# Optimization experiments

Hardware: AMD Instinct MI355X
Metric: run time of the kernel (lower is better)

The kernel has to match this reference:

```python
"""Hybrid decoder residual block with Hymba-style parallel head groups.

Each layer: RMSNorm -> ONE combined input projection whose columns are split
between an HGRN2 head group (gated linear recurrence with state expansion,
chunkwise form) and an RG-LRU head group (Griffin recurrent branch with a
width-4 causal depthwise conv). Group outputs are concatenated and passed
through ONE output projection, then a residual add. Next: RMSNorm -> gated MLP
with a width-3 causal depthwise conv between up-projection and activation ->
residual add. A final RMSNorm closes the trunk.

Input  x: (BATCH, SEQ, D_MODEL) float32
Output  : (BATCH, SEQ, D_MODEL)
"""
import jax, jax.numpy as jnp
from jax import lax
import numpy as np

D_MODEL = 4096
BATCH = 8
SEQ = 2048
DEPTH = 1

D_MIX = D_MODEL
HG_WIDTH = D_MIX // 2
HG_HEAD_DIM = 128
HG_HEADS = HG_WIDTH // HG_HEAD_DIM
HG_CHUNK = 64
LRU_WIDTH = D_MIX - HG_WIDTH
LRU_BLOCKS = 16
LRU_BLOCK_DIM = LRU_WIDTH // LRU_BLOCKS
LRU_CONV = 4
LRU_C = 8.0
D_FF = 256 * ((8 * D_MODEL // 3 + 255) // 256)
FFN_CONV = 3
EPS = 1e-6
IN_WIDTHS = (HG_WIDTH, HG_WIDTH, HG_WIDTH, HG_WIDTH, LRU_WIDTH, LRU_WIDTH)
IN_TOTAL = sum(IN_WIDTHS)
IN_SPLIT = tuple(int(v) for v in np.cumsum(IN_WIDTHS)[:-1])


def rmsnorm(x, w):
    x32 = x.astype(jnp.float32)
    y = x32 * lax.rsqrt(jnp.mean(x32 * x32, axis=-1, keepdims=True) + EPS)
    return (y * w.astype(jnp.float32)).astype(x.dtype)


def causal_dwconv(x, w, b):
    width = w.shape[0]
    seq = x.shape[1]
    xp = jnp.pad(x, ((0, 0), (width - 1, 0), (0, 0)))
    y = b + xp[:, 0:seq, :] * w[0]
    for j in range(1, width):
        y = y + xp[:, j:j + seq, :] * w[j]
    return y


def hgrn2_chunk_scan(q, k, v, g):
    bsz, seq, nh, dk = q.shape
    dv = v.shape[-1]
    n = seq // HG_CHUNK

    def to_chunks(t):
        return t.reshape(bsz, n, HG_CHUNK, nh, t.shape[-1]).transpose(1, 0, 3, 2, 4)

    causal = jnp.tril(jnp.ones((HG_CHUNK, HG_CHUNK), dtype=bool))[:, :, None]

    def step(state, inp):
        qc, kc, vc, gc = inp
        b = jnp.cumsum(gc, axis=2)
        o_inter = jnp.einsum('bhtk,bhkv->bhtv', qc * jnp.exp(b), state)
        diff = b[:, :, :, None, :] - b[:, :, None, :, :]
        decay = jnp.exp(jnp.where(causal, diff, -jnp.inf))
        scores = jnp.einsum('bhtk,bhtsk,bhsk->bhts', qc, decay, kc)
        o = o_inter + jnp.einsum('bhts,bhsv->bhtv', scores, vc)
        b_last = b[:, :, -1:, :]
        state = (jnp.exp(b_last[:, :, 0, :])[..., None] * state
                 + jnp.einsum('bhsk,bhsv->bhkv', kc * jnp.exp(b_last - b), vc))
        return state, o

    init = jnp.zeros((bsz, nh, dk, dv), jnp.float32)
    _, o = lax.scan(step, init, (to_chunks(q), to_chunks(k), to_chunks(v), to_chunks(g)))
    return o.transpose(1, 0, 3, 2, 4).reshape(bsz, seq, nh, dv)


def hgrn2_group(q_raw, f_raw, i_raw, g_raw, lb, norm_w):
    bsz, seq, _ = q_raw.shape
    q = jax.nn.silu(q_raw.astype(jnp.float32))
    f = lb + (1.0 - lb) * jax.nn.sigmoid(f_raw.astype(jnp.float32))
    k = 1.0 - f
    logf = jnp.log(f)
    v = i_raw.astype(jnp.float32)
    shp = (bsz, seq, HG_HEADS, HG_HEAD_DIM)
    o = hgrn2_chunk_scan(q.reshape(shp), k.reshape(shp), v.reshape(shp), logf.reshape(shp))
    o = rmsnorm(o, norm_w.reshape(HG_HEADS, HG_HEAD_DIM))
    return o.reshape(bsz, seq, HG_WIDTH) * jax.nn.silu(g_raw.astype(jnp.float32))


def _lin_combine(c1, c2):
    a1, b1 = c1
    a2, b2 = c2
    return a1 * a2, a2 * b1 + b2


def rglru_group(x_raw, y_raw, conv_w, conv_b, wa, ba, wx, bx, lam):
    bsz, seq, _ = x_raw.shape
    xb = causal_dwconv(x_raw, conv_w, conv_b).astype(jnp.float32)
    xblk = xb.reshape(bsz, seq, LRU_BLOCKS, LRU_BLOCK_DIM)
    r = jax.nn.sigmoid(jnp.einsum('bsnd,nde->bsne', xblk, wa).reshape(bsz, seq, LRU_WIDTH) + ba)
    i = jax.nn.sigmoid(jnp.einsum('bsnd,nde->bsne', xblk, wx).reshape(bsz, seq, LRU_WIDTH) + bx)
    log_a = -LRU_C * r * jax.nn.softplus(-lam.astype(jnp.float32))
    a = jnp.exp(log_a)
    mult = jnp.sqrt(-jnp.expm1(2.0 * log_a))
    mult = mult.at[:, 0].set(1.0)
    u = xb * i * mult
    _, h = lax.associative_scan(_lin_combine, (a, u), axis=1)
    return h * jax.nn.gelu(y_raw.astype(jnp.float32))


def setup_inputs(seed: int = 0) -> dict:
    key = jax.random.key(seed)
    ks = jax.random.split(key, 20)
    f32 = jnp.float32
    nrm = lambda k, shp, s: (jax.random.normal(k, shp, f32) * s)
    x = jax.random.normal(ks[0], (BATCH, SEQ, D_MODEL), f32)
    ln1_w = 1.0 + nrm(ks[1], (DEPTH, D_MODEL), 0.02)
    w_in = nrm(ks[2], (DEPTH, D_MODEL, IN_TOTAL), D_MODEL ** -0.5)
    lb_gamma = nrm(ks[3], (DEPTH + 1, HG_WIDTH), 0.5)
    hg_norm_w = 1.0 + nrm(ks[4], (DEPTH, HG_WIDTH), 0.02)
    lru_conv_w = nrm(ks[5], (DEPTH, LRU_CONV, LRU_WIDTH), LRU_CONV ** -0.5)
    lru_conv_b = nrm(ks[6], (DEPTH, LRU_WIDTH), 0.02)
    lru_wa = nrm(ks[7], (DEPTH, LRU_BLOCKS, LRU_BLOCK_DIM, LRU_BLOCK_DIM), LRU_BLOCK_DIM ** -0.5)
    lru_ba = nrm(ks[8], (DEPTH, LRU_WIDTH), 0.1)
    lru_wx = nrm(ks[9], (DEPTH, LRU_BLOCKS, LRU_BLOCK_DIM, LRU_BLOCK_DIM), LRU_BLOCK_DIM ** -0.5)
    lru_bx = nrm(ks[10], (DEPTH, LRU_WIDTH), 0.1)
    a_c = jax.random.uniform(ks[11], (DEPTH, LRU_WIDTH), f32, 0.9, 0.999)
    a0 = a_c ** (1.0 / LRU_C)
    lru_lambda = jnp.log(a0) - jnp.log1p(-a0)
    lru_norm_w = 1.0 + nrm(ks[12], (DEPTH, LRU_WIDTH), 0.02)
    w_out = nrm(ks[13], (DEPTH, D_MIX, D_MODEL), D_MIX ** -0.5)
    ln2_w = 1.0 + nrm(ks[14], (DEPTH, D_MODEL), 0.02)
    ffn_w_up = nrm(ks[15], (DEPTH, D_MODEL, 2 * D_FF), D_MODEL ** -0.5)
    ffn_conv_w = nrm(ks[16], (DEPTH, FFN_CONV, 2 * D_FF), FFN_CONV ** -0.5)
    ffn_conv_b = nrm(ks[17], (DEPTH, 2 * D_FF), 0.02)
    ffn_w_down = nrm(ks[18], (DEPTH, D_FF, D_MODEL), D_FF ** -0.5)
    final_norm_w = 1.0 + nrm(ks[19], (D_MODEL,), 0.02)
    return {'x': x, 'ln1_w': ln1_w, 'w_in': w_in, 'lb_gamma': lb_gamma,
            'hg_norm_w': hg_norm_w, 'lru_conv_w': lru_conv_w, 'lru_conv_b': lru_conv_b,
            'lru_wa': lru_wa, 'lru_ba': lru_ba, 'lru_wx': lru_wx, 'lru_bx': lru_bx,
            'lru_lambda': lru_lambda, 'lru_norm_w': lru_norm_w, 'w_out': w_out,
            'ln2_w': ln2_w, 'ffn_w_up': ffn_w_up, 'ffn_conv_w': ffn_conv_w,
            'ffn_conv_b': ffn_conv_b, 'ffn_w_down': ffn_w_down, 'final_norm_w': final_norm_w}


def reference(x, ln1_w, w_in, lb_gamma, hg_norm_w, lru_conv_w, lru_conv_b, lru_wa, lru_ba,
              lru_wx, lru_bx, lru_lambda, lru_norm_w, w_out, ln2_w, ffn_w_up, ffn_conv_w,
              ffn_conv_b, ffn_w_down, final_norm_w):
    lb_all = jnp.cumsum(jax.nn.softmax(lb_gamma.astype(jnp.float32), axis=0), axis=0)
    h = x
    for l in range(DEPTH):
        hn = rmsnorm(h, ln1_w[l])
        proj = jnp.einsum('bsd,de->bse', hn, w_in[l])
        q_r, f_r, i_r, g_r, x_r, y_r = jnp.split(proj, IN_SPLIT, axis=-1)
        o_hg = hgrn2_group(q_r, f_r, i_r, g_r, lb_all[l], hg_norm_w[l])
        o_lru = rglru_group(x_r, y_r, lru_conv_w[l], lru_conv_b[l], lru_wa[l], lru_ba[l],
                            lru_wx[l], lru_bx[l], lru_lambda[l])
        o_lru = rmsnorm(o_lru, lru_norm_w[l])
        mix = jnp.concatenate([o_hg, o_lru], axis=-1).astype(h.dtype)
        h = h + jnp.einsum('bse,ed->bsd', mix, w_out[l])
        hn = rmsnorm(h, ln2_w[l])
        up = jnp.einsum('bsd,df->bsf', hn, ffn_w_up[l])
        up = causal_dwconv(up, ffn_conv_w[l], ffn_conv_b[l])
        gate, val = jnp.split(up, [D_FF], axis=-1)
        h = h + jnp.einsum('bsf,fd->bsd', jax.nn.silu(gate) * val, ffn_w_down[l])
    return rmsnorm(h, final_norm_w)
```

## Files before the change

kernel.hip:

```cpp
#include <hip/hip_runtime.h>
#include <cstdio>
#include <cstdint>

#ifndef MK_N_LAUNCHES
#define MK_N_LAUNCHES 1
#endif

namespace pg8 {
#define PG8_LAS __attribute__((address_space(3)))
typedef unsigned short bf16_t;
typedef short bf16x8 __attribute__((ext_vector_type(8)));
typedef float f32x4 __attribute__((ext_vector_type(4)));
typedef unsigned u32x4 __attribute__((ext_vector_type(4)));
typedef unsigned u32x2 __attribute__((ext_vector_type(2)));
constexpr int BM = 256, BK = 64, HALF = 128, HTB = HALF * BK * 2, STAGE_BYTES = 8 * HTB, NXCD = 8, WGM = 8;

__host__ __device__ __forceinline__ int lds_byte(int r, int c) { const int st = (r >> 4) * 2 + (c >> 5), rr = r & 15, cc = c & 31, ob = rr * 64 + cc * 2; return st * 1024 + (ob ^ (((ob >> 9) & 1) << 5)); }
__host__ __device__ __forceinline__ void stage_rc(int b, int& R, int& C) { const int st = b / 1024, sb = b % 1024, swz = sb ^ (((sb >> 9) & 1) << 5); R = (st >> 1) * 16 + swz / 64; C = (st & 1) * 32 + (swz % 64) / 2; }
__host__ __device__ __forceinline__ int perm32(int rho) { const int n = rho >> 4, i = rho & 15; return 8 * (i >> 2) + 4 * n + (i & 3); }

struct Unit { int pm, pn; };
struct Gemm { const bf16_t* A; const bf16_t* Bt; int M, N, K; };

struct StaticOrder {
    int nM, nN, nwg, G, c;
    __host__ __device__ void init(int M, int N, int G_, int c_) { nM = M / BM; nN = N / BM; nwg = nM * nN; G = G_; c = c_; }
    __host__ __device__ bool next(int i, Unit& u) const {
        const long L = (long)i * G + c; if (L >= nwg) return false;
        int wgid = (int)L; { const int q = nwg / NXCD, r = nwg % NXCD, xcd = wgid % NXCD, off = wgid / NXCD; wgid = (xcd < r ? xcd * (q + 1) : r * (q + 1) + (xcd - r) * q) + off; }
        const int nig = WGM * nN, gid = wgid / nig, fm = gid * WGM, gsz = (nM - fm) < WGM ? (nM - fm) : WGM;
        u.pm = fm + ((wgid % nig) % gsz); u.pn = (wgid % nig) / gsz; return true;
    }
    __device__ __forceinline__ void a_ready(const Unit&) const {}
    __device__ __forceinline__ void done(const Unit&) const {}
};

// ... 2 lines not shown
struct DynTailOrder : StaticOrder {
    unsigned* counter; volatile PG8_LAS unsigned* slot; int nstatic, ntail;
    __device__ __forceinline__ void init2(int M, int N, int G_, int c_, unsigned* counter_, volatile PG8_LAS unsigned* slot_) { init(M, N, G_, c_); counter = counter_; slot = slot_; nstatic = nwg / G; ntail = nwg % G; }
    __device__ __forceinline__ bool next(int i, Unit& u) const {
        if (i < nstatic) return StaticOrder::next(i, u);
        if (i > nstatic || ntail == 0) return false;
        if (threadIdx.x == 0) { const unsigned t = __hip_atomic_fetch_add(counter, 1u, __ATOMIC_RELAXED, __HIP_MEMORY_SCOPE_AGENT); *slot = t; }
        asm volatile("s_waitcnt lgkmcnt(0)" ::: "memory"); __builtin_amdgcn_s_barrier(); asm volatile("" ::: "memory");
        const unsigned t = *slot;
        if (t >= (unsigned)ntail) return false;
        StaticOrder T = *this; T.c = (int)t;
        return T.StaticOrder::next(nstatic, u);
    }
};

template <class Epi, class Sched, bool ALIGN_EPI = false, bool SP2 = false, bool AROWPERM = false, bool MIDSCALE = false>
__device__ __forceinline__ void gemm_phase(PG8_LAS unsigned char* lds, const Gemm g, const Sched& S, const Epi& E, const PG8_LAS float* midtab = nullptr, int midpm0 = 0) {
    const int tid = threadIdx.x, wid = __builtin_amdgcn_readfirstlane(tid >> 6), lane = tid & 63, wr = wid >> 2, wc = wid & 3, fr = lane & 15, fq = lane >> 4;
    const int K = g.K, nt = K / BK;
    unsigned voffA[2], voffB[2];
#pragma unroll
    for (int i = 0; i < 2; ++i) { int R, C; stage_rc(tid * 16 + i * 8192, R, C); const int Rb = Epi::PERM ? ((R & ~31) + perm32(R & 31)) : R;
        const int Ra = AROWPERM ? (128 * (R >> 6) + (R & 63)) : R;
        voffA[i] = (unsigned)(Ra * K + C) * 2u; voffB[i] = (unsigned)(Rb * K + C) * 2u; }
    const size_t kstep = (size_t)(BK * 2);
    const size_t hstepB = (size_t)HALF * K * 2;
    const size_t hstepA = AROWPERM ? (size_t)64 * K * 2 : (size_t)HALF * K * 2;
    const size_t tstep = (size_t)BM * K * 2;
    const unsigned ldsw = (unsigned)wid * 1024u;
    const int aoff = lds_byte(wr * 64 + fr, fq * 8), boff = lds_byte(wc * 32 + fr, fq * 8);
#define PG8_SA(b, h) (((b) * 2 + (h)) * HTB)
#define PG8_SB(b, h) ((4 + (b) * 2 + (h)) * HTB)
#define PG8_STAGE(bufoff, gbase, voff) do { _Pragma("unroll") for (int _i = 0; _i < 2; ++_i) \
        __builtin_amdgcn_global_load_lds((const unsigned*)((const char*)(gbase) + (voff)[_i]), (PG8_LAS unsigned*)(lds + (bufoff) + ldsw + _i * 8192), 16, 0, 0); } while (0)
#define PG8_LDA(dst, b, h) do { _Pragma("unroll") for (int m = 0; m < 4; ++m) _Pragma("unroll") for (int k = 0; k < 2; ++k) dst[m][k] = *(const PG8_LAS bf16x8*)(lds + PG8_SA(b, h) + aoff + m * 2048 + k * 1024); } while (0)
#define PG8_LDB(dst, b, h) do { _Pragma("unroll") for (int n = 0; n < 2; ++n) _Pragma("unroll") for (int k = 0; k < 2; ++k) dst[n][k] = *(const PG8_LAS bf16x8*)(lds + PG8_SB(b, h) + boff + n * 2048 + k * 1024); } while (0)
#define PG8_MMA(ai, bj, At, Bt) do { __builtin_amdgcn_s_setprio(1); _Pragma("unroll") for (int m = 0; m < 4; ++m) _Pragma("unroll") for (int n = 0; n < 2; ++n) _Pragma("unroll") for (int k = 0; k < 2; ++k) \
        acc[ai][bj][m][n] = __builtin_amdgcn_mfma_f32_16x16x32_bf16(Bt[n][k], At[m][k], acc[ai][bj][m][n], 0, 0, 0); __builtin_amdgcn_s_setprio(0); } while (0)
#define PG8_WAIT_V(n) asm volatile("s_waitcnt vmcnt(" #n ")" ::: "memory")
#define PG8_WAIT_L(n) asm volatile("s_waitcnt lgkmcnt(" #n ")" ::: "memory")
#define PG8_BAR __builtin_amdgcn_s_barrier()
#define PG8_SCHED __builtin_amdgcn_sched_barrier(0)
    Unit cur, nxt; int ui = 0;
    if (!S.next(0, cur)) return;
    f32x4 acc[2][2][4][2];
#pragma unroll
    for (int a = 0; a < 2; ++a)
#pragma unroll
        for (int b = 0; b < 2; ++b)
#pragma unroll
            for (int m = 0; m < 4; ++m)
#pragma unroll
                for (int n = 0; n < 2; ++n) acc[a][b][m][n] = (f32x4){0.f, 0.f, 0.f, 0.f};
    bf16x8 At[4][2], B0[2][2], B1[2][2];
    const char* cA = (const char*)g.A + (size_t)cur.pm * tstep; const char* cB = (const char*)g.Bt + (size_t)cur.pn * tstep;
    S.a_ready(cur);
    if constexpr (SP2) {
        PG8_STAGE(PG8_SB(0, 0), cB, voffB); PG8_STAGE(PG8_SB(0, 1), cB + hstepB, voffB); PG8_STAGE(PG8_SA(0, 0), cA, voffA); PG8_STAGE(PG8_SA(0, 1), cA + hstepA, voffA);
        if (wr == 1) PG8_BAR;
        PG8_WAIT_V(2); PG8_BAR;
        PG8_STAGE(PG8_SB(1, 0), cB + kstep, voffB); PG8_STAGE(PG8_SA(1, 0), cA + kstep, voffA); PG8_STAGE(PG8_SB(1, 1), cB + hstepB + kstep, voffB);
        PG8_WAIT_V(6); PG8_BAR;
    } else {
        PG8_STAGE(PG8_SB(0, 0), cB, voffB); PG8_STAGE(PG8_SA(0, 0), cA, voffA); PG8_STAGE(PG8_SB(0, 1), cB + hstepB, voffB); PG8_STAGE(PG8_SA(0, 1), cA + hstepA, voffA);
        if (wr == 1) PG8_BAR;
        PG8_WAIT_V(4); PG8_BAR;
        PG8_STAGE(PG8_SB(1, 0), cB + kstep, voffB); PG8_STAGE(PG8_SA(1, 0), cA + kstep, voffA); PG8_STAGE(PG8_SB(1, 1), cB + hstepB + kstep, voffB);
        PG8_WAIT_V(6); PG8_BAR;
    }
    for (;;) {
        const bool has_next = S.next(ui + 1, nxt);
// ... 40 lines not shown
            PG8_STAGE(PG8_SB(1, 1), b3 + hstepB, voffB);
            PG8_WAIT_V(6); PG8_BAR; PG8_MMA(1, 1, At, B1); PG8_BAR;
            }
        }
        if constexpr (ALIGN_EPI) { if (wr == 0) PG8_BAR; }
        E(acc, cur, wr, wc, fr, fq); S.done(cur);
        if (!has_next) break;
#pragma unroll
        for (int a = 0; a < 2; ++a)
#pragma unroll
            for (int b = 0; b < 2; ++b)
#pragma unroll
                for (int m = 0; m < 4; ++m)
#pragma unroll
                    for (int n = 0; n < 2; ++n) acc[a][b][m][n] = (f32x4){0.f, 0.f, 0.f, 0.f};
        cur = nxt; cA = nA; cB = nB; ++ui;
        if constexpr (ALIGN_EPI) { if (wr == 1) PG8_BAR; }
    }
    PG8_WAIT_V(0);
    if constexpr (!ALIGN_EPI) { if (wr == 0) PG8_BAR; }
    PG8_BAR;
#undef PG8_SA
#undef PG8_SB
#undef PG8_STAGE
#undef PG8_LDA
#undef PG8_LDB
#undef PG8_MMA
#undef PG8_WAIT_V
#undef PG8_WAIT_L
#undef PG8_BAR
#undef PG8_SCHED
// ... 16 lines not shown

constexpr size_t MiB = 1u << 20;
constexpr size_t WS_CTL = 0, CTL_ZERO_BYTES = 1 * MiB;
constexpr size_t WS_WIN = 1 * MiB;
constexpr size_t WS_WOUT = WS_WIN + (size_t)NIN * D * 2;
constexpr size_t WS_WUP = WS_WOUT + (size_t)D * D * 2;
constexpr size_t WS_WDN = WS_WUP + (size_t)NUP * D * 2;
constexpr size_t WS_XN = WS_WDN + (size_t)D * DFF * 2;
constexpr size_t WS_PROJ = WS_XN + (size_t)M * D * 2;
constexpr size_t WS_ACT = WS_PROJ;
constexpr size_t WS_MIX = WS_PROJ + (size_t)M * NIN * 2;
constexpr size_t WS_SIDE = WS_MIX + (size_t)M * D * 2;
constexpr size_t WS_SSQL = WS_SIDE + (size_t)NSTRIP * 4 * NUP * 4;
constexpr size_t WS_SSQ2 = WS_SSQL + (size_t)16 * M * 4;
constexpr size_t WS_RSTG = WS_SSQ2 + (size_t)M * 64 * 4;
constexpr size_t WS_END = WS_RSTG + (size_t)M * 4;
constexpr int CW_TMO = 0, CW_CODE = 1, CW_BAR = 4096;

constexpr int RING_OFF = 0, RING_BYTES = 131072;
constexpr int LDSCTL_OFF = 143360, MISC_OFF = LDSCTL_OFF + 320;
constexpr int LDS_BYTES = 147456;

#define GAS __attribute__((address_space(1)))
#define LAS __attribute__((address_space(3)))
typedef unsigned short bf16;
typedef unsigned v4u __attribute__((ext_vector_type(4)));
typedef unsigned v2u __attribute__((ext_vector_type(2)));
typedef float f32x4 __attribute__((ext_vector_type(4)));
typedef float f32x2 __attribute__((ext_vector_type(2)));
typedef GAS unsigned gu32;
#define RLX_AGENT __ATOMIC_RELAXED, __HIP_MEMORY_SCOPE_AGENT
#define LDS_WAIT() asm volatile("s_waitcnt lgkmcnt(0)" ::: "memory")
#define VM_WAIT() asm volatile("s_waitcnt vmcnt(0)" ::: "memory")
__device__ __forceinline__ unsigned f2bf(float f) { unsigned u = __builtin_bit_cast(unsigned, f); return (u + 0x7fffu + ((u >> 16) & 1u)) >> 16; }
__device__ __forceinline__ unsigned pk2(float lo, float hi) { return f2bf(lo) | (f2bf(hi) << 16); }
typedef __bf16 bf16x2_t __attribute__((ext_vector_type(2)));
// ... 64 lines not shown
        }
    }
    __syncthreads();
}

struct Frame {
    LAS unsigned char* lds;
    volatile LAS unsigned* MISC;
    gu32* ctl;
    int tid, lane, wave;
    int vcu, G;
    const float* x; float* out;
    const float *ln1_w, *w_in, *lb_gamma, *hg_norm_w, *lru_conv_w, *lru_conv_b, *lru_wa, *lru_ba, *lru_wx, *lru_bx, *lru_lambda, *lru_norm_w, *w_out, *ln2_w, *w_up, *ffn_conv_w, *ffn_conv_b, *w_down, *final_norm_w;
    bf16 *Win_t, *Wout_t, *Wup_t, *Wdn_t;
    bf16 *XN, *PROJ, *MIX, *ACT;
    float *SIDE, *SSQL, *SSQ2, *RSTG;
};

__device__ __forceinline__ float wave_sum(float v) {
#pragma unroll
    for (int o = 1; o < 64; o <<= 1) v += __shfl_xor(v, o);
    return v;
}

__device__ __forceinline__ void p0_transpose_item(const float* W, int N, bf16* WT, int ldt, int dst_row, int k0, int n0, LAS float* scr, int lane, const float* kscale = nullptr, int kdst = -1) {
    if (kdst < 0) kdst = k0;
#pragma unroll 8
    for (int i = 0; i < 32; ++i) { const int kk = 2 * i + (lane >> 5); scr[kk * 33 + (lane & 31)] = __builtin_nontemporal_load(&W[(size_t)(k0 + kk) * N + n0 + (lane & 31)]); }
    LDS_WAIT(); asm volatile("" ::: "memory");
    const int c = lane & 7;
    f32x4 sc0 = (f32x4){1.f, 1.f, 1.f, 1.f}, sc1 = sc0;
// ... 40 lines not shown
            p0_transpose_item(F.w_up, NUP, F.Wup_t, D, drow, 64 * kb, n0, scr, F.lane, F.ln2_w); }
    }
}
__device__ __forceinline__ void p0_prologue(Frame& F) {
    const int gw = F.vcu * NWAVES + F.wave, NGW = F.G * NWAVES;
    p_convert_w<0>(F);
    for (int m = gw; m < M; m += NGW) rms_row_to_bf16(F.lane, F.x + (size_t)m * D, F.ln1_w, F.XN + (size_t)m * D);
}
__device__ __forceinline__ void p_convert_wdown(Frame& F, int rank, int nw) {
    LAS float* scr = (LAS float*)(F.lds + RING_OFF + F.wave * 16384);
    constexpr int I_DN = (DFF / 64) * (D / 32);
    for (int it = rank * NWAVES + F.wave; it < I_DN; it += nw * NWAVES) { const int nblk = D / 32, kb = it / nblk, nb = it % nblk;
        p0_transpose_item(F.w_down, D, F.Wdn_t, DFF, 32 * nb, 64 * kb, 32 * nb, scr, F.lane); }
}
struct EpiProj {
    static constexpr bool PERM = true;
    bf16* O; const float* lb_gamma;
    __device__ __forceinline__ void operator()(const pg8::f32x4 (&acc)[2][2][4][2], const pg8::Unit& u, int wr, int wc, int fr, int fq) const {
        const int row0 = u.pm * 256 + wr * 64 + fr, col0 = u.pn * 256 + wc * 32 + 8 * fq;
        const int grp = u.pn >> 3;
        float oml[2][8];
        if (grp == 1) {
#pragma unroll
            for (int bj = 0; bj < 2; ++bj)
#pragma unroll
                for (int j = 0; j < 8; ++j) { const int c = col0 + bj * 128 + j - HGW; oml[bj][j] = __builtin_amdgcn_rcpf(1.0f + fexp(lb_gamma[c] - lb_gamma[HGW + c])); }
        } else {
#pragma unroll
            for (int bj = 0; bj < 2; ++bj)
#pragma unroll
                for (int j = 0; j < 8; ++j) oml[bj][j] = 0.f;
// ... 9 lines not shown
                    if (grp == 0 || grp == 3) {
#pragma unroll
                        for (int j = 0; j < 8; ++j) v[j] = siluf_(v[j]);
                    } else if (grp == 1) {
#pragma unroll
                        for (int j = 0; j < 8; ++j) v[j] = oml[bj][j] * __builtin_amdgcn_rcpf(1.0f + fexp(v[j]));
                    } else if (grp == 5) {
#pragma unroll
                        for (int j = 0; j < 8; ++j) v[j] = gelu_tanh_(v[j]);
                    }
                    pg8::u32x4 w; w.x = pg8::cvt_pk_bf16(v[0], v[1]); w.y = pg8::cvt_pk_bf16(v[2], v[3]); w.z = pg8::cvt_pk_bf16(v[4], v[5]); w.w = pg8::cvt_pk_bf16(v[6], v[7]);
                    *(pg8::u32x4*)(rowp + bj * 128) = w; } }
    }
};
struct EpiRes2 {
    static constexpr bool PERM = true;
    const float* x; bf16* H; float* ssq;
    __device__ __forceinline__ void operator()(const pg8::f32x4 (&acc)[2][2][4][2], const pg8::Unit& u, int wr, int wc, int fr, int fq) const {
        const int row0 = u.pm * 256 + wr * 64 + fr, col0 = u.pn * 256 + wc * 32 + 8 * fq;
#pragma unroll
        for (int ai = 0; ai < 2; ++ai) {
            pg8::f32x4 r[4][2][2];
#pragma unroll
            for (int m = 0; m < 4; ++m) { const size_t off = (size_t)(row0 + ai * 128 + m * 16) * D + col0;
#pragma unroll
                for (int bj = 0; bj < 2; ++bj) { r[m][bj][0] = *(const pg8::f32x4*)(x + off + bj * 128); r[m][bj][1] = *(const pg8::f32x4*)(x + off + bj * 128 + 4); } }
#pragma unroll
            for (int m = 0; m < 4; ++m) { const int row = row0 + ai * 128 + m * 16; const size_t off = (size_t)row * D + col0; float ss = 0.f;
#pragma unroll
                for (int bj = 0; bj < 2; ++bj) { const pg8::f32x4 v0 = r[m][bj][0] + acc[ai][bj][m][0], v1 = r[m][bj][1] + acc[ai][bj][m][1];
                    ss += ((v0[0] * v0[0] + v0[1] * v0[1]) + (v0[2] * v0[2] + v0[3] * v0[3])) + ((v1[0] * v1[0] + v1[1] * v1[1]) + (v1[2] * v1[2] + v1[3] * v1[3]));
                    pg8::u32x4 w; w.x = pg8::cvt_pk_bf16(v0[0], v0[1]); w.y = pg8::cvt_pk_bf16(v0[2], v0[3]); w.z = pg8::cvt_pk_bf16(v1[0], v1[1]); w.w = pg8::cvt_pk_bf16(v1[2], v1[3]);
                    *(pg8::u32x4*)(H + off + bj * 128) = w; }
                ss += __shfl_xor(ss, 16); ss += __shfl_xor(ss, 32);
                if (fq == 0) ssq[(size_t)row * 64 + u.pn * 4 + wc] = ss; }
            asm volatile("" ::: "memory");
        }
    }
};
struct EpiRes4 {
    static constexpr bool PERM = true;
    bf16* H;
    __device__ __forceinline__ void operator()(const pg8::f32x4 (&acc)[2][2][4][2], const pg8::Unit& u, int wr, int wc, int fr, int fq) const {
        const int row0 = u.pm * 256 + wr * 64 + fr, col0 = u.pn * 256 + wc * 32 + 8 * fq;
#pragma unroll
        for (int ai = 0; ai < 2; ++ai) {
            pg8::u32x4 r[4][2];
#pragma unroll
            for (int m = 0; m < 4; ++m) { const size_t off = (size_t)(row0 + ai * 128 + m * 16) * D + col0;
#pragma unroll
                for (int bj = 0; bj < 2; ++bj) r[m][bj] = *(const pg8::u32x4*)(H + off + bj * 128); }
#pragma unroll
            for (int m = 0; m < 4; ++m) { const size_t off = (size_t)(row0 + ai * 128 + m * 16) * D + col0;
#pragma unroll
                for (int bj = 0; bj < 2; ++bj) { const pg8::u32x4 h = r[m][bj]; const pg8::f32x4 a0 = acc[ai][bj][m][0], a1 = acc[ai][bj][m][1];
                    pg8::u32x4 w; w.x = pg8::cvt_pk_bf16(bf_lo(h.x) + a0[0], bf_hi(h.x) + a0[1]); w.y = pg8::cvt_pk_bf16(bf_lo(h.y) + a0[2], bf_hi(h.y) + a0[3]);
                    w.z = pg8::cvt_pk_bf16(bf_lo(h.z) + a1[0], bf_hi(h.z) + a1[1]); w.w = pg8::cvt_pk_bf16(bf_lo(h.w) + a1[2], bf_hi(h.w) + a1[3]);
                    *(pg8::u32x4*)(H + off + bj * 128) = w; } }
            asm volatile("" ::: "memory");
        }
    }
};
template <int CTRL> __device__ __forceinline__ float dppf(float v) { return __builtin_bit_cast(float, __builtin_amdgcn_update_dpp(0, __builtin_bit_cast(int, v), CTRL, 0xf, 0xf, true)); }
template <int CTRL> __device__ __forceinline__ float dppr(float v) { return __builtin_bit_cast(float, __builtin_amdgcn_mov_dpp(__builtin_bit_cast(int, v), CTRL, 0xf, 0xf, false)); }
struct EpiUp {
    static constexpr bool PERM = true;
    bf16* ACT; float* SIDE; const float* cw; const float* cb; const LAS float* rst; int pm0; const float* rstg;
    __device__ __forceinline__ void operator()(const pg8::f32x4 (&acc)[2][2][4][2], const pg8::Unit& u, int wr, int wc, int fr, int fq) const {
        const int strip = u.pm * 2 + wr;
        const int gc0 = u.pn * 128 + wc * 32 + 8 * fq;
        float* side = SIDE + (size_t)strip * 4 * NUP;
        const bool l15 = (fr == 15), l14 = (fr >= 14);
        float rs[8];
#pragma unroll
        for (int g = 0; g < 8; ++g) rs[g] = ((unsigned)(u.pm - pm0) < 8u) ? rst[(u.pm - pm0) * 256 + wr * 128 + g * 16 + fr] : __hip_atomic_load(rstg + u.pm * 256 + wr * 128 + g * 16 + fr, __ATOMIC_RELAXED, __HIP_MEMORY_SCOPE_AGENT);
        unsigned pk[8][2];
#pragma unroll
        for (int n = 0; n < 2; ++n) {
            const int gc = gc0 + 4 * n;
            const pg8::f32x4 wg0 = *(const pg8::f32x4*)(cw + gc), wg1 = *(const pg8::f32x4*)(cw + NUP + gc), wg2 = *(const pg8::f32x4*)(cw + 2 * NUP + gc), bg = *(const pg8::f32x4*)(cb + gc);
            const pg8::f32x4 wv0 = *(const pg8::f32x4*)(cw + DFF + gc), wv1 = *(const pg8::f32x4*)(cw + NUP + DFF + gc), wv2 = *(const pg8::f32x4*)(cw + 2 * NUP + DFF + gc), bv = *(const pg8::f32x4*)(cb + DFF + gc);
            pg8::f32x4 PG = (pg8::f32x4){0.f, 0.f, 0.f, 0.f}, PV = PG;
#pragma unroll
            for (int g = 0; g < 8; ++g) {
                const pg8::f32x4 Gv = acc[g >> 2][0][g & 3][n] * rs[g], Vv = acc[g >> 2][1][g & 3][n] * rs[g];
                if (g == 0 && fr < 2) { *(pg8::f32x4*)(side + (size_t)fr * NUP + gc) = Gv; *(pg8::f32x4*)(side + (size_t)fr * NUP + DFF + gc) = Vv; }
                if (g == 7 && fr >= 14) { *(pg8::f32x4*)(side + (size_t)(fr - 12) * NUP + gc) = Gv; *(pg8::f32x4*)(side + (size_t)(fr - 12) * NUP + DFF + gc) = Vv; }
                float o[4];
#pragma unroll
                for (int j = 0; j < 4; ++j) {
                    const float g1 = dppr<0x121>(l15 ? PG[j] : Gv[j]), g2 = dppr<0x122>(l14 ? PG[j] : Gv[j]);
                    const float v1 = dppr<0x121>(l15 ? PV[j] : Vv[j]), v2 = dppr<0x122>(l14 ? PV[j] : Vv[j]);
                    const float cg = bg[j] + wg2[j] * Gv[j] + wg1[j] * g1 + wg0[j] * g2;
                    const float cv = bv[j] + wv2[j] * Vv[j] + wv1[j] * v1 + wv0[j] * v2;
                    o[j] = siluf_(cg) * cv;
                }
                pk[g][0] = (n == 0) ? pg8::cvt_pk_bf16(o[0], o[1]) : pk[g][0]; pk[g][1] = (n == 0) ? pg8::cvt_pk_bf16(o[2], o[3]) : pk[g][1];
                if (n == 1) { pg8::u32x4 w; w.x = pk[g][0]; w.y = pk[g][1]; w.z = pg8::cvt_pk_bf16(o[0], o[1]); w.w = pg8::cvt_pk_bf16(o[2], o[3]);
                    *(pg8::u32x4*)(ACT + (size_t)(strip * 128 + g * 16 + fr) * DFF + gc0) = w; }
                PG = Gv; PV = Vv;
            }
        }
    }
};

#define LBAR() do { asm volatile("s_waitcnt lgkmcnt(0)" ::: "memory"); __builtin_amdgcn_s_barrier(); asm volatile("" ::: "memory"); } while (0)
typedef short bf16x8_t __attribute__((ext_vector_type(8)));
__device__ __forceinline__ float row16_sum(float v) {
    v += __builtin_bit_cast(float, __builtin_amdgcn_update_dpp(0, __builtin_bit_cast(int, v), 0x128, 0xf, 0xf, false));
    v += __builtin_bit_cast(float, __builtin_amdgcn_update_dpp(0, __builtin_bit_cast(int, v), 0x124, 0xf, 0xf, false));
    v += __builtin_bit_cast(float, __builtin_amdgcn_update_dpp(0, __builtin_bit_cast(int, v), 0x122, 0xf, 0xf, false));
    v += __builtin_bit_cast(float, __builtin_amdgcn_update_dpp(0, __builtin_bit_cast(int, v), 0x121, 0xf, 0xf, false));
    return v;
}
__device__ __forceinline__ void hgrn_unit(Frame& F, int b, int h) {
    constexpr int QS = 0, KS = 16384, GS = 32768, KT = 49152, VT = 67584, TS = 144, PS = 86016, OS = 95232, OSS = 528, SEGS = 129024, DEC = 133120;
    LAS unsigned char* L = F.lds;
// ... 220 lines not shown
struct Args { const float* in[20]; float* out; unsigned char* ws; int ph_lo, ph_hi; };
__global__ void __launch_bounds__(NWAVES * 64, 2) fwd_kernel(Args args) {
    extern __shared__ __attribute__((aligned(16))) unsigned char lds[];
    Frame F;
    F.lds = (LAS unsigned char*)lds;
    F.MISC = (volatile LAS unsigned*)(F.lds + MISC_OFF);
    F.tid = threadIdx.x; F.lane = F.tid & 63; F.wave = __builtin_amdgcn_readfirstlane(F.tid >> 6);
    F.G = gridDim.x; { const int bx = blockIdx.x; F.vcu = (F.G % 8 == 0) ? (bx % 8) * (F.G / 8) + bx / 8 : bx; }
    unsigned char* ws = args.ws;
    F.ctl = (gu32*)(ws + WS_CTL);
    F.x = args.in[0]; F.ln1_w = args.in[1]; F.w_in = args.in[2]; F.lb_gamma = args.in[3]; F.hg_norm_w = args.in[4]; F.lru_conv_w = args.in[5]; F.lru_conv_b = args.in[6];
    F.lru_wa = args.in[7]; F.lru_ba = args.in[8]; F.lru_wx = args.in[9]; F.lru_bx = args.in[10]; F.lru_lambda = args.in[11]; F.lru_norm_w = args.in[12]; F.w_out = args.in[13];
    F.ln2_w = args.in[14]; F.w_up = args.in[15]; F.ffn_conv_w = args.in[16]; F.ffn_conv_b = args.in[17]; F.w_down = args.in[18]; F.final_norm_w = args.in[19]; F.out = args.out;
    F.Win_t = (bf16*)(ws + WS_WIN); F.Wout_t = (bf16*)(ws + WS_WOUT); F.Wup_t = (bf16*)(ws + WS_WUP); F.Wdn_t = (bf16*)(ws + WS_WDN);
    F.XN = (bf16*)(ws + WS_XN); F.PROJ = (bf16*)(ws + WS_PROJ); F.MIX = (bf16*)(ws + WS_MIX); F.ACT = (bf16*)(ws + WS_ACT);
    F.SIDE = (float*)(ws + WS_SIDE); F.SSQL = (float*)(ws + WS_SSQL); F.SSQ2 = (float*)(ws + WS_SSQ2); F.RSTG = (float*)(ws + WS_RSTG);
    for (int u = F.tid; u < (LDS_BYTES - LDSCTL_OFF) / 4; u += NWAVES * 64) ((LAS unsigned*)(F.lds + LDSCTL_OFF))[u] = 0u;
    __syncthreads();
    XcdBarrier bar; bar.bar = (unsigned*)(F.ctl + CW_BAR); bar.x = 0; bar.st = nullptr;
    if (MK_N_LAUNCHES == 1) bar = xcd_barrier_post((unsigned*)(F.ctl + CW_BAR), F.MISC + 8);
    const int lo = args.ph_lo, hi = args.ph_hi;
#define IN(k) (lo <= (k) && (k) < hi)
#define SEAM(k) do { if (IN(k) && IN((k) + 1)) xcd_barrier(bar); } while (0)
    const int gw = F.vcu * NWAVES + F.wave, NGW = F.G * NWAVES;

    if (IN(0)) { p0_prologue(F); } SEAM(0);
    if (IN(1)) { pg8::Gemm g{F.XN, F.Win_t, M, NIN, D}; pg8::StaticOrder S; S.init(M, NIN, F.G, (int)blockIdx.x);
        EpiProj E{F.PROJ, F.lb_gamma};
        pg8::gemm_phase<EpiProj, pg8::StaticOrder, PG8_ALIGN, PG8_SP2, false>(F.lds + RING_OFF, g, S, E); } SEAM(1);
    if (IN(2)) { const int half = F.G >> 1;
        if (F.vcu < half) { for (int u = F.vcu; u < 128; u += half) hgrn_unit(F, u >> 4, u & 15); }
        else { for (int u = F.vcu - half; u < 128; u += half) lru_unit(F, u >> 4, u & 15); }
        p_convert_w<1>(F); }
    if (IN(2) && IN(4)) xcd_barrier(bar);
    if (IN(4)) { LAS float* RSTL = (LAS float*)(F.lds + RING_BYTES); const int x8 = (int)(blockIdx.x & 7);
        for (int r = F.tid; r < 2048; r += NWAVES * 64) { const size_t row = (size_t)2048 * x8 + r; float sacc = 0.f;
#pragma unroll
            for (int q = 0; q < 16; ++q) sacc += F.SSQL[(size_t)q * M + row];
            RSTL[r] = __builtin_amdgcn_rsqf(sacc * (1.0f / LRUW) + EPS); }
        __syncthreads();
        pg8::Gemm g{F.MIX, F.Wout_t, M, D, D}; pg8::StaticOrder S; S.init(M, D, F.G, (int)blockIdx.x);
        EpiRes2 E{F.x, F.XN, F.SSQ2};
        pg8::gemm_phase<EpiRes2, pg8::StaticOrder, PG8_ALIGN, PG8_SP2, false, true>(F.lds + RING_OFF, g, S, E, RSTL, 8 * x8);
        p_convert_w<2>(F); }
    if (IN(4) && IN(6)) xcd_barrier(bar);
    if (IN(6)) { LAS float* RST = (LAS float*)(F.lds + RING_BYTES); const int x8 = (int)(blockIdx.x & 7);
        for (int r = F.tid; r < 2048; r += NWAVES * 64) { const GAS f32x4* p = (const GAS f32x4*)(F.SSQ2 + (size_t)(2048 * x8 + r) * 64); float sacc = 0.f;
#pragma unroll
            for (int q = 0; q < 16; ++q) { const f32x4 v = p[q]; sacc += (v.x + v.y) + (v.z + v.w); }
            const float rv = __builtin_amdgcn_rsqf(sacc * (1.0f / D) + EPS); RST[r] = rv;
            if (F.G != 256 || (r >> 6) == (int)(blockIdx.x >> 3)) __hip_atomic_store(F.RSTG + (size_t)2048 * x8 + r, rv, RLX_AGENT); }
        __syncthreads();
        pg8::Gemm g{F.XN, F.Wup_t, M, NUP, D}; pg8::DynTailOrder S; S.init2(M, NUP, F.G, (int)blockIdx.x, (unsigned*)(F.ctl + 32), (volatile LAS unsigned*)(F.MISC + 24));
        EpiUp E{F.ACT, F.SIDE, F.ffn_conv_w, F.ffn_conv_b, RST, 8 * x8, F.RSTG};
        pg8::gemm_phase<EpiUp, pg8::DynTailOrder, PG8_ALIGN, PG8_SP2, true>(F.lds + RING_OFF, g, S, E);
        p_convert_wdown(F, F.vcu, F.G); }
    SEAM(6);
    if (IN(7)) { const size_t total = (size_t)NSTRIP * DFF;
        for (size_t i = (size_t)F.vcu * 512 + F.tid; i < total; i += (size_t)F.G * 512) { const int s = (int)(i / DFF), c = (int)(i % DFF);
            if ((s & 15) == 0) continue;
            const float* sp = F.SIDE + (size_t)(s - 1) * 4 * NUP; const float* sc = F.SIDE + (size_t)s * 4 * NUP;
            const float gm2 = sp[2 * (size_t)NUP + c], gm1 = sp[3 * (size_t)NUP + c], g0 = sc[c], g1 = sc[(size_t)NUP + c];
            const float vm2 = sp[2 * (size_t)NUP + DFF + c], vm1 = sp[3 * (size_t)NUP + DFF + c], v0 = sc[DFF + c], v1 = sc[(size_t)NUP + DFF + c];
            const float wg0 = F.ffn_conv_w[c], wg1 = F.ffn_conv_w[NUP + c], wg2 = F.ffn_conv_w[2 * NUP + c], bg = F.ffn_conv_b[c];
            const float wv0 = F.ffn_conv_w[DFF + c], wv1 = F.ffn_conv_w[NUP + DFF + c], wv2 = F.ffn_conv_w[2 * NUP + DFF + c], bv = F.ffn_conv_b[DFF + c];
            const float cg0 = bg + wg2 * g0 + wg1 * gm1 + wg0 * gm2, cv0 = bv + wv2 * v0 + wv1 * vm1 + wv0 * vm2;
            const float cg1 = bg + wg2 * g1 + wg1 * g0 + wg0 * gm1, cv1 = bv + wv2 * v1 + wv1 * v0 + wv0 * vm1;
            F.ACT[(size_t)(s * 128) * DFF + c] = (bf16)f2bf(siluf_(cg0) * cv0); F.ACT[(size_t)(s * 128 + 1) * DFF + c] = (bf16)f2bf(siluf_(cg1) * cv1); } } SEAM(7);
    if (IN(8)) { pg8::Gemm g{F.ACT, F.Wdn_t, M, D, DFF}; pg8::StaticOrder S; S.init(M, D, F.G, (int)blockIdx.x);
        EpiRes4 E{F.XN};
// ... 27 lines not shown
```

Before: 5.864 ms.

## Remap up-GEMM A rows so each lane holds consecutive rows; prefetch conv weights to LDS

Adds a new A-row permutation mode for the FFN up-projection GEMM, so that each lane's accumulators cover 8 consecutive sequence rows. The width-3 causal conv in the epilogue can then be done mostly in registers, with a single DPP shift per strip edge instead of per-element DPP row shifts. The conv weights and biases are also repacked into a per-column-tile table in the prologue. That table is prefetched into a new double-buffered LDS region via global_load_lds before each tile, replacing scattered global loads in the epilogue. LDS use grows by 16 KB, which could affect occupancy, and the side-buffer and ACT row indexing change with it, so correctness depends on the permutation matching.

```diff
diff --git a/kernel.hip b/kernel.hip
--- a/kernel.hip
+++ b/kernel.hip
@@ -19,7 +19,7 @@
 __host__ __device__ __forceinline__ void stage_rc(int b, int& R, int& C) { const int st = b / 1024, sb = b % 1024, swz = sb ^ (((sb >> 9) & 1) << 5); R = (st >> 1) * 16 + swz / 64; C = (st & 1) * 32 + (swz % 64) / 2; }
 __host__ __device__ __forceinline__ int perm32(int rho) { const int n = rho >> 4, i = rho & 15; return 8 * (i >> 2) + 4 * n + (i & 3); }
 
-struct Unit { int pm, pn; };
+struct Unit { int pm, pn, par; };
 struct Gemm { const bf16_t* A; const bf16_t* Bt; int M, N, K; };
 
 struct StaticOrder {
@@ -52,18 +52,18 @@
     }
 };
 
-template <class Epi, class Sched, bool ALIGN_EPI = false, bool SP2 = false, bool AROWPERM = false, bool MIDSCALE = false>
+template <class Epi, class Sched, bool ALIGN_EPI = false, bool SP2 = false, int AROWPERM = 0, bool MIDSCALE = false>
 __device__ __forceinline__ void gemm_phase(PG8_LAS unsigned char* lds, const Gemm g, const Sched& S, const Epi& E, const PG8_LAS float* midtab = nullptr, int midpm0 = 0) {
     const int tid = threadIdx.x, wid = __builtin_amdgcn_readfirstlane(tid >> 6), lane = tid & 63, wr = wid >> 2, wc = wid & 3, fr = lane & 15, fq = lane >> 4;
     const int K = g.K, nt = K / BK;
     unsigned voffA[2], voffB[2];
 #pragma unroll
     for (int i = 0; i < 2; ++i) { int R, C; stage_rc(tid * 16 + i * 8192, R, C); const int Rb = Epi::PERM ? ((R & ~31) + perm32(R & 31)) : R;
-        const int Ra = AROWPERM ? (128 * (R >> 6) + (R & 63)) : R;
+        const int Ra = AROWPERM == 2 ? (128 * (R >> 6) + 8 * (R & 15) + ((R >> 4) & 3)) : AROWPERM == 1 ? (128 * (R >> 6) + (R & 63)) : R;
         voffA[i] = (unsigned)(Ra * K + C) * 2u; voffB[i] = (unsigned)(Rb * K + C) * 2u; }
     const size_t kstep = (size_t)(BK * 2);
     const size_t hstepB = (size_t)HALF * K * 2;
-    const size_t hstepA = AROWPERM ? (size_t)64 * K * 2 : (size_t)HALF * K * 2;
+    const size_t hstepA = AROWPERM == 2 ? (size_t)4 * K * 2 : AROWPERM == 1 ? (size_t)64 * K * 2 : (size_t)HALF * K * 2;
     const size_t tstep = (size_t)BM * K * 2;
     const unsigned ldsw = (unsigned)wid * 1024u;
     const int aoff = lds_byte(wr * 64 + fr, fq * 8), boff = lds_byte(wc * 32 + fr, fq * 8);
@@ -93,6 +93,8 @@
     bf16x8 At[4][2], B0[2][2], B1[2][2];
     const char* cA = (const char*)g.A + (size_t)cur.pm * tstep; const char* cB = (const char*)g.Bt + (size_t)cur.pn * tstep;
     S.a_ready(cur);
+    cur.par = 0;
+    if constexpr (Epi::HAS_PRE) E.pre(cur, wid, lane);
     if constexpr (SP2) {
         PG8_STAGE(PG8_SB(0, 0), cB, voffB); PG8_STAGE(PG8_SB(0, 1), cB + hstepB, voffB); PG8_STAGE(PG8_SA(0, 0), cA, voffA); PG8_STAGE(PG8_SA(0, 1), cA + hstepA, voffA);
         if (wr == 1) PG8_BAR;
@@ -163,7 +165,8 @@
                 for (int m = 0; m < 4; ++m)
 #pragma unroll
                     for (int n = 0; n < 2; ++n) acc[a][b][m][n] = (f32x4){0.f, 0.f, 0.f, 0.f};
-        cur = nxt; cA = nA; cB = nB; ++ui;
+        cur = nxt; cA = nA; cB = nB; ++ui; cur.par = ui & 1;
+        if constexpr (Epi::HAS_PRE) E.pre(cur, wid, lane);
         if constexpr (ALIGN_EPI) { if (wr == 1) PG8_BAR; }
     }
     PG8_WAIT_V(0);
@@ -210,12 +213,13 @@
 constexpr size_t WS_SSQL = WS_SIDE + (size_t)NSTRIP * 4 * NUP * 4;
 constexpr size_t WS_SSQ2 = WS_SSQL + (size_t)16 * M * 4;
 constexpr size_t WS_RSTG = WS_SSQ2 + (size_t)M * 64 * 4;
-constexpr size_t WS_END = WS_RSTG + (size_t)M * 4;
+constexpr size_t WS_CT = WS_RSTG + (size_t)M * 4;
+constexpr size_t WS_END = WS_CT + (size_t)(NUP / 256) * 1024 * 4;
 constexpr int CW_TMO = 0, CW_CODE = 1, CW_BAR = 4096;
 
 constexpr int RING_OFF = 0, RING_BYTES = 131072;
 constexpr int LDSCTL_OFF = 143360, MISC_OFF = LDSCTL_OFF + 320;
-constexpr int LDS_BYTES = 147456;
+constexpr int LDS_BYTES = 163840, WL_OFF = 147456;
 
 #define GAS __attribute__((address_space(1)))
 #define LAS __attribute__((address_space(3)))
@@ -310,7 +314,7 @@
     const float *ln1_w, *w_in, *lb_gamma, *hg_norm_w, *lru_conv_w, *lru_conv_b, *lru_wa, *lru_ba, *lru_wx, *lru_bx, *lru_lambda, *lru_norm_w, *w_out, *ln2_w, *w_up, *ffn_conv_w, *ffn_conv_b, *w_down, *final_norm_w;
     bf16 *Win_t, *Wout_t, *Wup_t, *Wdn_t;
     bf16 *XN, *PROJ, *MIX, *ACT;
-    float *SIDE, *SSQL, *SSQ2, *RSTG;
+    float *SIDE, *SSQL, *SSQ2, *RSTG, *CT;
 };
 
 __device__ __forceinline__ float wave_sum(float v) {
@@ -381,7 +385,7 @@
         p0_transpose_item(F.w_down, D, F.Wdn_t, DFF, 32 * nb, 64 * kb, 32 * nb, scr, F.lane); }
 }
 struct EpiProj {
-    static constexpr bool PERM = true;
+    static constexpr bool PERM = true, HAS_PRE = false;
     bf16* O; const float* lb_gamma;
     __device__ __forceinline__ void operator()(const pg8::f32x4 (&acc)[2][2][4][2], const pg8::Unit& u, int wr, int wc, int fr, int fq) const {
         const int row0 = u.pm * 256 + wr * 64 + fr, col0 = u.pn * 256 + wc * 32 + 8 * fq;
@@ -421,7 +425,7 @@
     }
 };
 struct EpiRes2 {
-    static constexpr bool PERM = true;
+    static constexpr bool PERM = true, HAS_PRE = false;
     const float* x; bf16* H; float* ssq;
     __device__ __forceinline__ void operator()(const pg8::f32x4 (&acc)[2][2][4][2], const pg8::Unit& u, int wr, int wc, int fr, int fq) const {
         const int row0 = u.pm * 256 + wr * 64 + fr, col0 = u.pn * 256 + wc * 32 + 8 * fq;
@@ -446,7 +450,7 @@
     }
 };
 struct EpiRes4 {
-    static constexpr bool PERM = true;
+    static constexpr bool PERM = true, HAS_PRE = false;
     bf16* H;
     __device__ __forceinline__ void operator()(const pg8::f32x4 (&acc)[2][2][4][2], const pg8::Unit& u, int wr, int wc, int fr, int fq) const {
         const int row0 = u.pm * 256 + wr * 64 + fr, col0 = u.pn * 256 + wc * 32 + 8 * fq;
@@ -469,45 +473,67 @@
     }
 };
 template <int CTRL> __device__ __forceinline__ float dppf(float v) { return __builtin_bit_cast(float, __builtin_amdgcn_update_dpp(0, __builtin_bit_cast(int, v), CTRL, 0xf, 0xf, true)); }
-template <int CTRL> __device__ __forceinline__ float dppr(float v) { return __builtin_bit_cast(float, __builtin_amdgcn_mov_dpp(__builtin_bit_cast(int, v), CTRL, 0xf, 0xf, false)); }
 struct EpiUp {
-    static constexpr bool PERM = true;
-    bf16* ACT; float* SIDE; const float* cw; const float* cb; const LAS float* rst; int pm0; const float* rstg;
+    static constexpr bool PERM = true, HAS_PRE = true;
+    bf16* ACT; float* SIDE; const float* cw; const float* cb; const LAS float* rst; int pm0; const float* rstg; LAS unsigned char* wl;
+    const float* ct;
+    __device__ __forceinline__ void pre(const pg8::Unit& u, int wid, int lane) const {
+        if (wid < 4) __builtin_amdgcn_global_load_lds((const unsigned*)(ct + (size_t)u.pn * 1024 + wid * 256 + lane * 4), (LAS unsigned*)(wl + u.par * 4096 + wid * 1024), 16, 0, 0);
+    }
     __device__ __forceinline__ void operator()(const pg8::f32x4 (&acc)[2][2][4][2], const pg8::Unit& u, int wr, int wc, int fr, int fq) const {
         const int strip = u.pm * 2 + wr;
         const int gc0 = u.pn * 128 + wc * 32 + 8 * fq;
         float* side = SIDE + (size_t)strip * 4 * NUP;
-        const bool l15 = (fr == 15), l14 = (fr >= 14);
         float rs[8];
-#pragma unroll
-        for (int g = 0; g < 8; ++g) rs[g] = ((unsigned)(u.pm - pm0) < 8u) ? rst[(u.pm - pm0) * 256 + wr * 128 + g * 16 + fr] : __hip_atomic_load(rstg + u.pm * 256 + wr * 128 + g * 16 + fr, __ATOMIC_RELAXED, __HIP_MEMORY_SCOPE_AGENT);
-        unsigned pk[8][2];
+        if ((unsigned)(u.pm - pm0) < 8u) { const pg8::f32x4 r0 = *(const LAS pg8::f32x4*)(rst + (u.pm - pm0) * 256 + wr * 128 + 8 * fr), r1 = *(const LAS pg8::f32x4*)(rst + (u.pm - pm0) * 256 + wr * 128 + 8 * fr + 4);
+            rs[0] = r0[0]; rs[1] = r0[1]; rs[2] = r0[2]; rs[3] = r0[3]; rs[4] = r1[0]; rs[5] = r1[1]; rs[6] = r1[2]; rs[7] = r1[3]; }
+        else {
+#pragma unroll
+            for (int g = 0; g < 8; ++g) rs[g] = __hip_atomic_load(rstg + u.pm * 256 + wr * 128 + 8 * fr + g, __ATOMIC_RELAXED, __HIP_MEMORY_SCOPE_AGENT); }
+        pg8::f32x4 (&X)[2][2][4][2] = const_cast<pg8::f32x4 (&)[2][2][4][2]>(acc);
+#pragma unroll
+        for (int g = 0; g < 8; ++g)
+#pragma unroll
+            for (int bj = 0; bj < 2; ++bj)
+#pragma unroll
+                for (int n = 0; n < 2; ++n) X[g >> 2][bj][g & 3][n] = X[g >> 2][bj][g & 3][n] * rs[g];
+        unsigned pk[8][4];
 #pragma unroll
         for (int n = 0; n < 2; ++n) {
             const int gc = gc0 + 4 * n;
-            const pg8::f32x4 wg0 = *(const pg8::f32x4*)(cw + gc), wg1 = *(const pg8::f32x4*)(cw + NUP + gc), wg2 = *(const pg8::f32x4*)(cw + 2 * NUP + gc), bg = *(const pg8::f32x4*)(cb + gc);
-            const pg8::f32x4 wv0 = *(const pg8::f32x4*)(cw + DFF + gc), wv1 = *(const pg8::f32x4*)(cw + NUP + DFF + gc), wv2 = *(const pg8::f32x4*)(cw + 2 * NUP + DFF + gc), bv = *(const pg8::f32x4*)(cb + DFF + gc);
-            pg8::f32x4 PG = (pg8::f32x4){0.f, 0.f, 0.f, 0.f}, PV = PG;
-#pragma unroll
-            for (int g = 0; g < 8; ++g) {
-                const pg8::f32x4 Gv = acc[g >> 2][0][g & 3][n] * rs[g], Vv = acc[g >> 2][1][g & 3][n] * rs[g];
-                if (g == 0 && fr < 2) { *(pg8::f32x4*)(side + (size_t)fr * NUP + gc) = Gv; *(pg8::f32x4*)(side + (size_t)fr * NUP + DFF + gc) = Vv; }
-                if (g == 7 && fr >= 14) { *(pg8::f32x4*)(side + (size_t)(fr - 12) * NUP + gc) = Gv; *(pg8::f32x4*)(side + (size_t)(fr - 12) * NUP + DFF + gc) = Vv; }
-                float o[4];
-#pragma unroll
-                for (int j = 0; j < 4; ++j) {
-                    const float g1 = dppr<0x121>(l15 ? PG[j] : Gv[j]), g2 = dppr<0x122>(l14 ? PG[j] : Gv[j]);
-                    const float v1 = dppr<0x121>(l15 ? PV[j] : Vv[j]), v2 = dppr<0x122>(l14 ? PV[j] : Vv[j]);
-                    const float cg = bg[j] + wg2[j] * Gv[j] + wg1[j] * g1 + wg0[j] * g2;
-                    const float cv = bv[j] + wv2[j] * Vv[j] + wv1[j] * v1 + wv0[j] * v2;
-                    o[j] = siluf_(cg) * cv;
-                }
-                pk[g][0] = (n == 0) ? pg8::cvt_pk_bf16(o[0], o[1]) : pk[g][0]; pk[g][1] = (n == 0) ? pg8::cvt_pk_bf16(o[2], o[3]) : pk[g][1];
-                if (n == 1) { pg8::u32x4 w; w.x = pk[g][0]; w.y = pk[g][1]; w.z = pg8::cvt_pk_bf16(o[0], o[1]); w.w = pg8::cvt_pk_bf16(o[2], o[3]);
-                    *(pg8::u32x4*)(ACT + (size_t)(strip * 128 + g * 16 + fr) * DFF + gc0) = w; }
-                PG = Gv; PV = Vv;
+            if (fr == 0) {
+                *(pg8::f32x4*)(side + gc) = X[0][0][0][n]; *(pg8::f32x4*)(side + DFF + gc) = X[0][1][0][n];
+                *(pg8::f32x4*)(side + (size_t)NUP + gc) = X[0][0][1][n]; *(pg8::f32x4*)(side + (size_t)NUP + DFF + gc) = X[0][1][1][n]; }
+            if (fr == 15) {
+                *(pg8::f32x4*)(side + 2 * (size_t)NUP + gc) = X[1][0][2][n]; *(pg8::f32x4*)(side + 2 * (size_t)NUP + DFF + gc) = X[1][1][2][n];
+                *(pg8::f32x4*)(side + 3 * (size_t)NUP + gc) = X[1][0][3][n]; *(pg8::f32x4*)(side + 3 * (size_t)NUP + DFF + gc) = X[1][1][3][n]; }
+#pragma unroll
+            for (int jp = 0; jp < 2; ++jp) {
+                typedef float f32x2_ __attribute__((ext_vector_type(2)));
+                const LAS float* wp = (const LAS float*)(wl + u.par * 4096) + wc * 32 + 8 * fq + 4 * n + 2 * jp;
+                const f32x2_ wg0 = *(const LAS f32x2_*)(wp), wg1 = *(const LAS f32x2_*)(wp + 128), wg2 = *(const LAS f32x2_*)(wp + 256), bg = *(const LAS f32x2_*)(wp + 384);
+                const f32x2_ wv0 = *(const LAS f32x2_*)(wp + 512), wv1 = *(const LAS f32x2_*)(wp + 640), wv2 = *(const LAS f32x2_*)(wp + 768), bv = *(const LAS f32x2_*)(wp + 896);
+                float o[8][2];
+#pragma unroll
+                for (int jj = 0; jj < 2; ++jj) { const int j = 2 * jp + jj;
+                    float Xg[8], Xv[8];
+#pragma unroll
+                    for (int g = 0; g < 8; ++g) { Xg[g] = X[g >> 2][0][g & 3][n][j]; Xv[g] = X[g >> 2][1][g & 3][n][j]; }
+                    const float hg7 = dppf<0x111>(Xg[7]), hg6 = dppf<0x111>(Xg[6]), hv7 = dppf<0x111>(Xv[7]), hv6 = dppf<0x111>(Xv[6]);
+#pragma unroll
+                    for (int g = 0; g < 8; ++g) {
+                        const float g1 = g >= 1 ? Xg[g >= 1 ? g - 1 : 0] : hg7, g2 = g >= 2 ? Xg[g >= 2 ? g - 2 : 0] : (g == 1 ? hg7 : hg6);
+                        const float v1 = g >= 1 ? Xv[g >= 1 ? g - 1 : 0] : hv7, v2 = g >= 2 ? Xv[g >= 2 ? g - 2 : 0] : (g == 1 ? hv7 : hv6);
+                        const float cg = bg[jj] + wg2[jj] * Xg[g] + wg1[jj] * g1 + wg0[jj] * g2;
+                        const float cv = bv[jj] + wv2[jj] * Xv[g] + wv1[jj] * v1 + wv0[jj] * v2;
+                        o[g][jj] = siluf_(cg) * cv; } }
+#pragma unroll
+                for (int g = 0; g < 8; ++g) pk[g][2 * n + jp] = pg8::cvt_pk_bf16(o[g][0], o[g][1]);
             }
         }
+#pragma unroll
+        for (int g = 0; g < 8; ++g) { pg8::u32x4 w; w.x = pk[g][0]; w.y = pk[g][1]; w.z = pk[g][2]; w.w = pk[g][3];
+            *(pg8::u32x4*)(ACT + (size_t)(strip * 128 + 8 * fr + g) * DFF + gc0) = w; }
     }
 };
 
@@ -758,8 +784,8 @@
     F.ln2_w = args.in[14]; F.w_up = args.in[15]; F.ffn_conv_w = args.in[16]; F.ffn_conv_b = args.in[17]; F.w_down = args.in[18]; F.final_norm_w = args.in[19]; F.out = args.out;
     F.Win_t = (bf16*)(ws + WS_WIN); F.Wout_t = (bf16*)(ws + WS_WOUT); F.Wup_t = (bf16*)(ws + WS_WUP); F.Wdn_t = (bf16*)(ws + WS_WDN);
     F.XN = (bf16*)(ws + WS_XN); F.PROJ = (bf16*)(ws + WS_PROJ); F.MIX = (bf16*)(ws + WS_MIX); F.ACT = (bf16*)(ws + WS_ACT);
-    F.SIDE = (float*)(ws + WS_SIDE); F.SSQL = (float*)(ws + WS_SSQL); F.SSQ2 = (float*)(ws + WS_SSQ2); F.RSTG = (float*)(ws + WS_RSTG);
-    for (int u = F.tid; u < (LDS_BYTES - LDSCTL_OFF) / 4; u += NWAVES * 64) ((LAS unsigned*)(F.lds + LDSCTL_OFF))[u] = 0u;
+    F.SIDE = (float*)(ws + WS_SIDE); F.SSQL = (float*)(ws + WS_SSQL); F.SSQ2 = (float*)(ws + WS_SSQ2); F.RSTG = (float*)(ws + WS_RSTG); F.CT = (float*)(ws + WS_CT);
+    for (int u = F.tid; u < (WL_OFF - LDSCTL_OFF) / 4; u += NWAVES * 64) ((LAS unsigned*)(F.lds + LDSCTL_OFF))[u] = 0u;
     __syncthreads();
     XcdBarrier bar; bar.bar = (unsigned*)(F.ctl + CW_BAR); bar.x = 0; bar.st = nullptr;
     if (MK_N_LAUNCHES == 1) bar = xcd_barrier_post((unsigned*)(F.ctl + CW_BAR), F.MISC + 8);
@@ -768,7 +794,9 @@
 #define SEAM(k) do { if (IN(k) && IN((k) + 1)) xcd_barrier(bar); } while (0)
     const int gw = F.vcu * NWAVES + F.wave, NGW = F.G * NWAVES;
 
-    if (IN(0)) { p0_prologue(F); } SEAM(0);
+    if (IN(0)) { p0_prologue(F);
+        for (int i = F.vcu * 512 + F.tid; i < (NUP / 256) * 1024; i += F.G * 512) { const int pn = i >> 10, a = (i >> 7) & 7, c = i & 127;
+            const int col = (a >> 2) * DFF + pn * 128 + c; F.CT[i] = (a & 3) == 3 ? F.ffn_conv_b[col] : F.ffn_conv_w[(size_t)(a & 3) * NUP + col]; } } SEAM(0);
     if (IN(1)) { pg8::Gemm g{F.XN, F.Win_t, M, NIN, D}; pg8::StaticOrder S; S.init(M, NIN, F.G, (int)blockIdx.x);
         EpiProj E{F.PROJ, F.lb_gamma};
         pg8::gemm_phase<EpiProj, pg8::StaticOrder, PG8_ALIGN, PG8_SP2, false>(F.lds + RING_OFF, g, S, E); } SEAM(1);
@@ -796,8 +824,8 @@
             if (F.G != 256 || (r >> 6) == (int)(blockIdx.x >> 3)) __hip_atomic_store(F.RSTG + (size_t)2048 * x8 + r, rv, RLX_AGENT); }
         __syncthreads();
         pg8::Gemm g{F.XN, F.Wup_t, M, NUP, D}; pg8::DynTailOrder S; S.init2(M, NUP, F.G, (int)blockIdx.x, (unsigned*)(F.ctl + 32), (volatile LAS unsigned*)(F.MISC + 24));
-        EpiUp E{F.ACT, F.SIDE, F.ffn_conv_w, F.ffn_conv_b, RST, 8 * x8, F.RSTG};
-        pg8::gemm_phase<EpiUp, pg8::DynTailOrder, PG8_ALIGN, PG8_SP2, true>(F.lds + RING_OFF, g, S, E);
+        EpiUp E{F.ACT, F.SIDE, F.ffn_conv_w, F.ffn_conv_b, RST, 8 * x8, F.RSTG, F.lds + WL_OFF, F.CT};
+        pg8::gemm_phase<EpiUp, pg8::DynTailOrder, PG8_ALIGN, PG8_SP2, 2>(F.lds + RING_OFF, g, S, E);
         p_convert_wdown(F, F.vcu, F.G); }
     SEAM(6);
     if (IN(7)) { const size_t total = (size_t)NSTRIP * DFF;
```

New measurement: 5.861 ms, median of 2. About the same (-0.1%).
